# Kernel optimization log

Measured on AMD Instinct MI355X. Metric: run time of the kernel, lower is better.

The kernel has to match this reference:

```python
"""Hybrid decoder layer: parallel DSA-style indexer-selected sparse attention and
FoX-style forgetting attention over the same RMS-normalised input, merged by
per-channel sigmoid gates (Griffin-style) and one output projection, then a
SwiGLU FFN and a gated per-layer input embedding, then a final RMSNorm.

Inputs:  x (BATCH, SEQ, D_MODEL) f32, p (DEPTH, BATCH, SEQ, 256) f32,
         positions (BATCH, SEQ) int32, per-layer parameters stacked on DEPTH.
Output:  (BATCH, SEQ, D_MODEL).
"""
import jax
import jax.numpy as jnp
from jax import lax
import numpy as np

D_MODEL = 2048
BATCH = 2
SEQ = 4096
DEPTH = 1

HEAD_DIM = 128
HA = 8
HA_KV = 2
H_IDX = 16
D_IDX = 64
TOPK_MAX = 256
HB = 8
ROPE_THETA = 500000.0
ROT_A = HEAD_DIM // 4
ROT_IDX = D_IDX // 4
Q_BLOCK = 128
D_FF = -(-8 * D_MODEL // (3 * 256)) * 256
D_PLE = 256
EPS = 1e-6
NEG_INF = float('-inf')

SPLIT_SIZES = (
    HA * HEAD_DIM,
    HA_KV * HEAD_DIM,
    HA_KV * HEAD_DIM,
    H_IDX * D_IDX,
    D_IDX,
    H_IDX,
    HB * HEAD_DIM,
    HB * HEAD_DIM,
    HB * HEAD_DIM,
    HB,
    D_MODEL,
    D_MODEL,
)
N_IN = sum(SPLIT_SIZES)


def rmsnorm(x, g):
    xf = x.astype(jnp.float32)
    xf = xf * lax.rsqrt(jnp.mean(xf * xf, axis=-1, keepdims=True) + EPS)
    return (xf * g.astype(jnp.float32)).astype(x.dtype)


def partial_rope(x, pos, rot):
    half = rot // 2
    inv_freq = ROPE_THETA ** (-jnp.arange(half, dtype=jnp.float32) / half)
    ang = pos.astype(jnp.float32)[:, :, None] * inv_freq
    cos = jnp.cos(ang)[:, :, None, :]
    sin = jnp.sin(ang)[:, :, None, :]
    x1 = x[..., :half].astype(jnp.float32)
    x2 = x[..., half:rot].astype(jnp.float32)
    rotated = jnp.concatenate([x1 * cos - x2 * sin, x2 * cos + x1 * sin], axis=-1).astype(x.dtype)
    return jnp.concatenate([rotated, x[..., rot:]], axis=-1)


def to_blocks(a):
    b, t = a.shape[:2]
    return jnp.moveaxis(a.reshape(b, t // Q_BLOCK, Q_BLOCK, *a.shape[2:]), 1, 0)


def from_blocks(a):
    a = jnp.moveaxis(a, 0, 1)
    return a.reshape(a.shape[0], a.shape[1] * a.shape[2], *a.shape[3:])


def dsa_sparse_attention(q, k, v, q_idx, k_idx, w_idx, top_k):
    t_len = q.shape[1]
    group = HA // HA_KV
    scale = HEAD_DIM ** -0.5
    key_pos = jnp.arange(t_len)
    t_blocks = key_pos.reshape(t_len // Q_BLOCK, Q_BLOCK)
    gather = jax.vmap(lambda table, idx: table[idx])

    def block(args):
        qb, qib, wib, tb = args
        nb = qb.shape[0]
        dots = jnp.einsum('bqhd,bsd->bqhs', qib, k_idx).astype(jnp.float32)
        score = jnp.einsum('bqh,bqhs->bqs', wib.astype(jnp.float32), jax.nn.relu(dots))
        causal = key_pos[None, :] <= tb[:, None]
        score = jnp.where(causal[None], score, NEG_INF)
        _, sel = lax.top_k(score, top_k)
        valid = sel <= tb[None, :, None]
        k_sel = gather(k, sel)
        v_sel = gather(v, sel)
        qg = qb.reshape(nb, Q_BLOCK, HA_KV, group, HEAD_DIM)
        logits = jnp.einsum('bqngd,bqsnd->bqngs', qg, k_sel).astype(jnp.float32) * scale
        logits = jnp.where(valid[:, :, None, None, :], logits, NEG_INF)
        prob = jax.nn.softmax(logits, axis=-1).astype(v.dtype)
        out = jnp.einsum('bqngs,bqsnd->bqngd', prob, v_sel)
        return out.reshape(nb, Q_BLOCK, HA * HEAD_DIM)

    out = lax.map(block, (to_blocks(q), to_blocks(q_idx), to_blocks(w_idx), t_blocks))
    return from_blocks(out)


def forgetting_attention(q, k, v, log_fcum):
    t_len = q.shape[1]
    scale = HEAD_DIM ** -0.5
    key_pos = jnp.arange(t_len)
    t_blocks = key_pos.reshape(t_len // Q_BLOCK, Q_BLOCK)
    c_keys = jnp.swapaxes(log_fcum, 1, 2)

    def block(args):
        qb, cb, tb = args
        nb = qb.shape[0]
        logits = jnp.einsum('bqhd,bshd->bhqs', qb, k).astype(jnp.float32) * scale
        logits = logits + jnp.swapaxes(cb, 1, 2)[..., None] - c_keys[:, :, None, :]
        causal = key_pos[None, :] <= tb[:, None]
        logits = jnp.where(causal[None, None], logits, NEG_INF)
        prob = jax.nn.softmax(logits, axis=-1).astype(v.dtype)
        out = jnp.einsum('bhqs,bshd->bqhd', prob, v)
        return out.reshape(nb, Q_BLOCK, HB * HEAD_DIM)

    out = lax.map(block, (to_blocks(q), to_blocks(log_fcum), t_blocks))
    return from_blocks(out)


def setup_inputs(seed: int = 0) -> dict:
    key = jax.random.key(seed)
    ks = jax.random.split(key, 17)
    f32 = jnp.float32

    def normal(k, shape, fan_in):
        return jax.random.normal(k, shape, f32) * fan_in ** -0.5

    def gain(k, shape):
        return 1.0 + 0.05 * jax.random.normal(k, shape, f32)

    wa = HA * HEAD_DIM
    wb = HB * HEAD_DIM
    return {
        'x': jax.random.normal(ks[0], (BATCH, SEQ, D_MODEL), f32),
        'p': jax.random.normal(ks[1], (DEPTH, BATCH, SEQ, D_PLE), f32),
        'positions': jnp.broadcast_to(jnp.arange(SEQ, dtype=jnp.int32), (BATCH, SEQ)),
        'g_mix': gain(ks[2], (DEPTH, D_MODEL)),
        'w_in': normal(ks[3], (DEPTH, D_MODEL, N_IN), D_MODEL),
        'b_f': 1.0 + 0.5 * jax.random.normal(ks[4], (DEPTH, HB), f32),
        'w_o_a': normal(ks[5], (DEPTH, wa, D_MODEL), wa),
        'w_o_b': normal(ks[6], (DEPTH, wb, D_MODEL), wb),
        'w_out': normal(ks[7], (DEPTH, D_MODEL, D_MODEL), D_MODEL),
        'g_ffn': gain(ks[8], (DEPTH, D_MODEL)),
        'w_ffn_gate': normal(ks[9], (DEPTH, D_MODEL, D_FF), D_MODEL),
        'w_ffn_up': normal(ks[10], (DEPTH, D_MODEL, D_FF), D_MODEL),
        'w_ffn_down': normal(ks[11], (DEPTH, D_FF, D_MODEL), D_FF),
        'g_ple': gain(ks[12], (DEPTH, D_MODEL)),
        'w_ple_gate': normal(ks[13], (DEPTH, D_MODEL, D_MODEL), D_MODEL),
        'w_ple_proj': normal(ks[14], (DEPTH, D_PLE, D_MODEL), D_PLE),
        'g_final': gain(ks[15], (D_MODEL,)),
    }


def reference(x, p, positions, g_mix, w_in, b_f, w_o_a, w_o_b, w_out, g_ffn,
              w_ffn_gate, w_ffn_up, w_ffn_down, g_ple, w_ple_gate, w_ple_proj, g_final):
    b, t_len, _ = x.shape
    top_k = min(TOPK_MAX, t_len // 4)
    split_at = [int(s) for s in np.cumsum(SPLIT_SIZES)[:-1]]
    for i in range(DEPTH):
        h = rmsnorm(x, g_mix[i])
        proj = h @ w_in[i]
        (q_a, k_a, v_a, q_i, k_i, w_i, q_b, k_b, v_b, f_b, gate_a, gate_b) = jnp.split(proj, split_at, axis=-1)

        q_a = partial_rope(q_a.reshape(b, t_len, HA, HEAD_DIM), positions, ROT_A)
        k_a = partial_rope(k_a.reshape(b, t_len, HA_KV, HEAD_DIM), positions, ROT_A)
        v_a = v_a.reshape(b, t_len, HA_KV, HEAD_DIM)
        q_i = partial_rope(q_i.reshape(b, t_len, H_IDX, D_IDX), positions, ROT_IDX)
        k_i = partial_rope(k_i[:, :, None, :], positions, ROT_IDX)[:, :, 0, :]
        w_i = w_i * (H_IDX ** -0.5 * D_IDX ** -0.5)
        out_a = dsa_sparse_attention(q_a, k_a, v_a, q_i, k_i, w_i, top_k)

        log_f = jax.nn.log_sigmoid(f_b.astype(jnp.float32) + b_f[i].astype(jnp.float32))
        log_fcum = jnp.cumsum(log_f, axis=1)
        out_b = forgetting_attention(q_b.reshape(b, t_len, HB, HEAD_DIM),
                                     k_b.reshape(b, t_len, HB, HEAD_DIM),
                                     v_b.reshape(b, t_len, HB, HEAD_DIM), log_fcum)

        y_a = out_a @ w_o_a[i]
        y_b = out_b @ w_o_b[i]
        mixed = jax.nn.sigmoid(gate_a) * y_a + jax.nn.sigmoid(gate_b) * y_b
        x = x + mixed @ w_out[i]

        h = rmsnorm(x, g_ffn[i])
        x = x + (jax.nn.silu(h @ w_ffn_gate[i]) * (h @ w_ffn_up[i])) @ w_ffn_down[i]

        h = rmsnorm(x, g_ple[i])
        x = x + jax.nn.sigmoid(h @ w_ple_gate[i]) * (p[i] @ w_ple_proj[i])
    return rmsnorm(x, g_final)
```

## Files before the change

### kernel.hip

```cpp
#include <hip/hip_runtime.h>
#include <hip/hip_cooperative_groups.h>
#include <stdint.h>
#include <cstdio>

#define LAS __attribute__((address_space(3)))
typedef _Float16 h16;
typedef _Float16 h16x8 __attribute__((ext_vector_type(8)));
typedef _Float16 h16x4 __attribute__((ext_vector_type(4)));
typedef _Float16 h16x2 __attribute__((ext_vector_type(2)));
typedef float f32x4 __attribute__((ext_vector_type(4)));
typedef float f32x2 __attribute__((ext_vector_type(2)));
typedef unsigned u32x4 __attribute__((ext_vector_type(4)));
typedef unsigned u32x2 __attribute__((ext_vector_type(2)));
typedef unsigned long long u64;
__device__ __forceinline__ int lane_id() { int r; asm volatile("v_mbcnt_lo_u32_b32 %0, -1, 0\n\tv_mbcnt_hi_u32_b32 %0, -1, %0" : "=v"(r)); return r; }

constexpr int NBATCH = 2, T = 4096, MTOK = NBATCH * T, DM = 2048;
constexpr int HA = 8, HAKV = 2, HIDX = 16, DIDX = 64, HB = 8, HD = 128;
constexpr int N_IN = 9816, N_INP = 9984, DFF = 5632, DPLE = 256, TOPK = 256;
constexpr float EPS = 1e-6f;
constexpr float ATT_SCALE = 0.08838834764831845f;

constexpr size_t MiB = 1u << 20;
constexpr size_t WS_CTL = 0;
constexpr size_t WS_RS = 512 * 1024;
constexpr size_t WS_ROPE = 1 * MiB;
constexpr size_t WS_CB = 3 * MiB;
constexpr size_t WS_LOGF = 3 * MiB + 512 * 1024;
constexpr size_t WS_MASK = 4 * MiB;
constexpr size_t WS_WIN = 8 * MiB;
constexpr size_t WS_OUTA = 8 * MiB, WS_OUTB = 24 * MiB, WS_P16 = 40 * MiB;
constexpr size_t WS_WOA = 47 * MiB, WS_WOB = 51 * MiB, WS_WOUT = 55 * MiB, WS_WGU = 63 * MiB, WS_WDN = 107 * MiB, WS_WPG = 129 * MiB, WS_WPP = 137 * MiB;
constexpr size_t WS_QA = 138 * MiB, WS_KA = 154 * MiB, WS_VA = 158 * MiB, WS_QI = 162 * MiB, WS_KI = 178 * MiB, WS_WI = 179 * MiB;
constexpr size_t WS_QB = 180 * MiB, WS_KB = 196 * MiB, WS_VB = 212 * MiB, WS_SIGA = 228 * MiB, WS_SIGB = 260 * MiB, WS_NBQ = 292 * MiB, WS_END = 296 * MiB;
constexpr size_t WS_MIXED = WS_QB;
constexpr size_t WS_H2 = WS_QA;
constexpr size_t WS_ACT = WS_QB;
constexpr size_t WS_PP = WS_QB;

namespace pg8 {
constexpr int BM = 256, BK = 64, HALF = 128, HTB = HALF * BK * 2, STAGE_BYTES = 8 * HTB, NXCD = 8, WGM = 8;
__host__ __device__ __forceinline__ int lds_byte(int r, int c) { const int st = (r >> 4) * 2 + (c >> 5), rr = r & 15, cc = c & 31, ob = rr * 64 + cc * 2; return st * 1024 + (ob ^ (((ob >> 9) & 1) << 5)); }
__host__ __device__ __forceinline__ void stage_rc(int b, int& R, int& C) { const int st = b / 1024, sb = b % 1024, swz = sb ^ (((sb >> 9) & 1) << 5); R = (st >> 1) * 16 + swz / 64; C = (st & 1) * 32 + (swz % 64) / 2; }
struct Unit { int pm, pn; };
struct Gemm { const h16* A; const h16* Bt; int M, N, K; };
struct StaticOrder {
    int nM, nN, nwg, G, c;
    __host__ __device__ void init(int M, int N, int G_, int c_) { nM = M / BM; nN = N / BM; nwg = nM * nN; G = G_; c = c_; }
    __host__ __device__ bool next(int i, Unit& u) const {
        const long L = (long)i * G + c; if (L >= nwg) return false;
        int wgid = (int)L; { const int q = nwg / NXCD, r = nwg % NXCD, xcd = wgid % NXCD, off = wgid / NXCD; wgid = (xcd < r ? xcd * (q + 1) : r * (q + 1) + (xcd - r) * q) + off; }
        const int nig = WGM * nN, gid = wgid / nig, fm = gid * WGM, gsz = (nM - fm) < WGM ? (nM - fm) : WGM;
        u.pm = fm + ((wgid % nig) % gsz); u.pn = (wgid % nig) / gsz; return true;
    }
};
template <class Epi>
__device__ __forceinline__ void gemm_phase(LAS unsigned char* lds, const Gemm g, const StaticOrder& S, const Epi& E, int wv) {
    int tid = wv * 64 + lane_id(); asm volatile("" : "+v"(tid));
    const int wid = __builtin_amdgcn_readfirstlane(tid >> 6), lane = tid & 63, wr = wid >> 2, wc = wid & 3, fr = lane & 15, fq = lane >> 4;
    const int K = g.K, nt = K / BK;
    unsigned voffA[2];
#pragma unroll
    for (int i = 0; i < 2; ++i) { int R, C; stage_rc(tid * 16 + i * 8192, R, C); voffA[i] = (unsigned)(R * K + C) * 2u; }
    const size_t kstep = (size_t)(BK * 2);
    const size_t hstep = (size_t)HALF * K * 2;
    const size_t tstep = 2 * hstep;
    const unsigned ldsw = (unsigned)wid * 1024u;
    const int aoff = lds_byte(wr * 64 + fr, fq * 8), boff = lds_byte(wc * 32 + fr, fq * 8);
#define PG8_SA(b, h) (((b) * 2 + (h)) * HTB)
#define PG8_SB(b, h) ((4 + (b) * 2 + (h)) * HTB)
#define PG8_STAGE(bufoff, gbase) do { _Pragma("unroll") for (int _i = 0; _i < 2; ++_i) \
        __builtin_amdgcn_global_load_lds((const unsigned*)((const char*)(gbase) + voffA[_i]), (LAS unsigned*)(lds + (bufoff) + ldsw + _i * 8192), 16, 0, 0); } while (0)
#define PG8_LDA(dst, b, h) do { _Pragma("unroll") for (int m = 0; m < 4; ++m) _Pragma("unroll") for (int k = 0; k < 2; ++k) dst[m][k] = *(const LAS h16x8*)(lds + PG8_SA(b, h) + aoff + m * 2048 + k * 1024); } while (0)
#define PG8_LDB(dst, b, h) do { _Pragma("unroll") for (int n = 0; n < 2; ++n) _Pragma("unroll") for (int k = 0; k < 2; ++k) dst[n][k] = *(const LAS h16x8*)(lds + PG8_SB(b, h) + boff + n * 2048 + k * 1024); } while (0)
#define PG8_MMA(ai, bj, At, Bt) do { __builtin_amdgcn_s_setprio(1); _Pragma("unroll") for (int m = 0; m < 4; ++m) _Pragma("unroll") for (int n = 0; n < 2; ++n) _Pragma("unroll") for (int k = 0; k < 2; ++k) \
        acc[ai][bj][m][n] = __builtin_amdgcn_mfma_f32_16x16x32_f16(Bt[n][k], At[m][k], acc[ai][bj][m][n], 0, 0, 0); __builtin_amdgcn_s_setprio(0); } while (0)
#define PG8_WAIT_V(n) asm volatile("s_waitcnt vmcnt(" #n ")" ::: "memory")
#define PG8_WAIT_L(n) asm volatile("s_waitcnt lgkmcnt(" #n ")" ::: "memory")
#define PG8_BAR __builtin_amdgcn_s_barrier()
#define PG8_SCHED __builtin_amdgcn_sched_barrier(0)
    Unit cur, nxt; int ui = 0;
    if (!S.next(0, cur)) return;
    f32x4 acc[2][2][4][2];
#pragma unroll
    for (int a = 0; a < 2; ++a)
#pragma unroll
        for (int b = 0; b < 2; ++b)
#pragma unroll
            for (int m = 0; m < 4; ++m)
#pragma unroll
                for (int n = 0; n < 2; ++n) acc[a][b][m][n] = (f32x4){0.f, 0.f, 0.f, 0.f};
    h16x8 At[4][2], B0[2][2], B1[2][2];
    const char* cA = (const char*)g.A + (size_t)cur.pm * tstep; const char* cB = (const char*)g.Bt + (size_t)cur.pn * tstep;
    PG8_STAGE(PG8_SB(0, 0), cB); PG8_STAGE(PG8_SA(0, 0), cA); PG8_STAGE(PG8_SB(0, 1), cB + hstep); PG8_STAGE(PG8_SA(0, 1), cA + hstep);
    if (wr == 1) PG8_BAR;
    PG8_WAIT_V(4); PG8_BAR;
    PG8_STAGE(PG8_SB(1, 0), cB + kstep); PG8_STAGE(PG8_SA(1, 0), cA + kstep); PG8_STAGE(PG8_SB(1, 1), cB + hstep + kstep);
    PG8_WAIT_V(6); PG8_BAR;
    for (;;) {
        const bool has_next = S.next(ui + 1, nxt);
        const char* nA = has_next ? (const char*)g.A + (size_t)nxt.pm * tstep : cA; const char* nB = has_next ? (const char*)g.Bt + (size_t)nxt.pn * tstep : cB;
        for (int t = 0; t < nt; t += 2) {
            const bool last = (t == nt - 2);
            const char* a1 = cA + (size_t)(t + 1) * kstep;
            const char* a2 = last ? nA : cA + (size_t)(t + 2) * kstep; const char* b2 = last ? nB : cB + (size_t)(t + 2) * kstep;
            const char* a3 = a2 + kstep; const char* b3 = b2 + kstep;
            PG8_LDB(B0, 0, 0); PG8_SCHED; PG8_LDA(At, 0, 0); PG8_STAGE(PG8_SA(1, 1), a1 + hstep);
            PG8_WAIT_L(8); PG8_BAR; PG8_WAIT_L(0); PG8_MMA(0, 0, At, B0); PG8_BAR; PG8_SCHED;
            PG8_LDB(B1, 0, 1); PG8_STAGE(PG8_SB(0, 0), b2);
            PG8_BAR; PG8_WAIT_L(0); PG8_MMA(0, 1, At, B1); PG8_BAR;
            PG8_LDA(At, 0, 1); PG8_STAGE(PG8_SA(0, 0), a2);
            PG8_BAR; PG8_WAIT_L(0); PG8_MMA(1, 0, At, B0); PG8_BAR; PG8_SCHED;
            PG8_STAGE(PG8_SB(0, 1), b2 + hstep);
            PG8_WAIT_V(6); PG8_BAR; PG8_MMA(1, 1, At, B1); PG8_BAR;
            PG8_LDB(B0, 1, 0); PG8_SCHED; PG8_LDA(At, 1, 0); PG8_STAGE(PG8_SA(0, 1), a2 + hstep);
            PG8_WAIT_L(8); PG8_BAR; PG8_WAIT_L(0); PG8_MMA(0, 0, At, B0); PG8_BAR; PG8_SCHED;
            PG8_LDB(B1, 1, 1); PG8_STAGE(PG8_SB(1, 0), b3);
            PG8_BAR; PG8_WAIT_L(0); PG8_MMA(0, 1, At, B1); PG8_BAR;
            PG8_LDA(At, 1, 1); PG8_STAGE(PG8_SA(1, 0), a3);
            PG8_BAR; PG8_WAIT_L(0); PG8_MMA(1, 0, At, B0); PG8_BAR; PG8_SCHED;
            PG8_STAGE(PG8_SB(1, 1), b3 + hstep);
            PG8_WAIT_V(6); PG8_BAR; PG8_MMA(1, 1, At, B1); PG8_BAR;
        }
        E(acc, cur, wr, wc, fr, fq);
        if (!has_next) break;
#pragma unroll
        for (int a = 0; a < 2; ++a)
#pragma unroll
            for (int b = 0; b < 2; ++b)
#pragma unroll
                for (int m = 0; m < 4; ++m)
#pragma unroll
                    for (int n = 0; n < 2; ++n) acc[a][b][m][n] = (f32x4){0.f, 0.f, 0.f, 0.f};
        cur = nxt; cA = nA; cB = nB; ++ui;
    }
    PG8_WAIT_V(0);
    if (wr == 0) PG8_BAR;
    PG8_BAR;
#undef PG8_SA
#undef PG8_SB
#undef PG8_STAGE
#undef PG8_LDA
#undef PG8_LDB
#undef PG8_MMA
#undef PG8_WAIT_V
#undef PG8_WAIT_L
#undef PG8_BAR
#undef PG8_SCHED
}
}
using pg8::Unit;
typedef f32x4 Acc[2][2][4][2];

__device__ __forceinline__ void st4h(h16* p, f32x4 v) { h16x4 o; o[0] = (h16)v[0]; o[1] = (h16)v[1]; o[2] = (h16)v[2]; o[3] = (h16)v[3]; *(h16x4*)p = o; }
__device__ __forceinline__ f32x4 ld4h(const h16* p) { const h16x4 o = *(const h16x4*)p; return (f32x4){(float)o[0], (float)o[1], (float)o[2], (float)o[3]}; }
__device__ __forceinline__ float sigmoidf_(float x) { return __builtin_amdgcn_rcpf(1.0f + __expf(-x)); }
__device__ __forceinline__ float logsigmoidf_(float z) { return fminf(z, 0.f) - __logf(1.0f + __expf(-fabsf(z))); }
__device__ __forceinline__ float wave_sum(float v) {
#pragma unroll
    for (int o = 1; o < 64; o <<= 1) v += __shfl_xor(v, o);
    return v;
}

struct EpiInProj {
    unsigned char* ws; const float* b_f;
    __device__ __forceinline__ void operator()(const Acc& acc, const Unit& u, int wr, int wc, int fr, int fq) const {
        const int pn = u.pn, row0 = u.pm * 256 + wr * 64 + fr;
        const float* ROPE = (const float*)(ws + WS_ROPE);
#pragma unroll
        for (int ai = 0; ai < 2; ++ai)
#pragma unroll
            for (int m = 0; m < 4; ++m) {
                const int row = row0 + ai * 128 + m * 16, b = row >> 12, t = row & 4095;
                const float* rp = ROPE + (size_t)row * 48;
#pragma unroll
                for (int bj = 0; bj < 2; ++bj) {
                    f32x4 v0 = acc[ai][bj][m][0], v1 = acc[ai][bj][m][1];
                    const int d0 = 32 * wc + 4 * fq;
                    if (pn < 6) {
                        size_t off;
                        if (pn < 4) off = WS_QA + (((size_t)(b * HA + pn * 2 + bj) * T + t) * HD) * 2;
                        else off = (pn == 4 ? WS_KA : WS_VA) + (((size_t)(b * HAKV + bj) * T + t) * HD) * 2;
                        h16* dst = (h16*)(ws + off);
                        if (pn < 5 && wc == 0) {
                            const f32x4 c = *(const f32x4*)(rp + 4 * fq), s = *(const f32x4*)(rp + 16 + 4 * fq);
                            const f32x4 y0 = v0 * c - v1 * s, y1 = v1 * c + v0 * s; v0 = y0; v1 = y1;
                        }
                        st4h(dst + d0, v0); st4h(dst + d0 + 16, v1);
                    } else if (pn < 11) {
                        const bool is_q = pn < 10;
                        if (is_q || bj == 0) {
                            if (is_q || wc < 2) {
                                const int dd = 32 * (wc & 1) + 4 * fq;
                                const size_t off = is_q ? WS_QI + ((size_t)row * 1024 + ((pn - 6) * 4 + 2 * bj + (wc >> 1)) * 64) * 2 : WS_KI + ((size_t)row * 64) * 2;
                                h16* dst = (h16*)(ws + off);
                                if ((wc & 1) == 0) {
                                    f32x4 pr;
#pragma unroll
                                    for (int j = 0; j < 4; ++j) pr[j] = __shfl_xor(v0[j], 32);
                                    const f32x4 c = *(const f32x4*)(rp + 32 + 4 * (fq & 1)), s = *(const f32x4*)(rp + 40 + 4 * (fq & 1));
                                    v0 = (fq < 2) ? (v0 * c - pr * s) : (v0 * c + pr * s);
                                }
                                st4h(dst + dd, v0); st4h(dst + dd + 16, v1);
                            } else if (wc == 2) {
                                *(f32x4*)((float*)(ws + WS_WI) + (size_t)row * 16 + 4 * fq) = v0 * 0.03125f;
                                if (fq < 2) { const f32x4 bf = *(const f32x4*)(b_f + 4 * fq); f32x4 o;
#pragma unroll
                                    for (int j = 0; j < 4; ++j) o[j] = logsigmoidf_(v1[j] + bf[j]);
                                    *(f32x4*)((float*)(ws + WS_LOGF) + (size_t)row * 8 + 4 * fq) = o; }
                            }
                        }
                    } else if (pn < 23) {
                        const int q = pn - 11, which = q >> 2, head = (q & 3) * 2 + bj;
                        h16* dst = (h16*)(ws + WS_QB + (size_t)which * (WS_KB - WS_QB)) + ((size_t)(b * HB + head) * T + t) * HD;
                        st4h(dst + d0, v0); st4h(dst + d0 + 16, v1);
                    } else {
                        const int q = pn - 23; const int col = (q & 7) * 256 + 128 * bj + d0;
                        h16* base = (h16*)(ws + WS_SIGA + (size_t)(q >> 3) * (WS_SIGB - WS_SIGA));
#pragma unroll
                        for (int j = 0; j < 4; ++j) { v0[j] = sigmoidf_(v0[j]); v1[j] = sigmoidf_(v1[j]); }
                        st4h(base + (size_t)row * DM + col, v0); st4h(base + (size_t)row * DM + col + 16, v1);
                    }
                }
            }
    }
};
static_assert(WS_VB - WS_KB == WS_KB - WS_QB, "QB/KB/VB equally spaced");
template <bool FIRST> struct EpiGate {
    const h16* SIG; h16* MIXED;
    __device__ __forceinline__ void operator()(const Acc& acc, const Unit& u, int wr, int wc, int fr, int fq) const {
        const int row0 = u.pm * 256 + wr * 64 + fr, col0 = u.pn * 256 + 32 * wc + 4 * fq;
#pragma unroll
        for (int ai = 0; ai < 2; ++ai)
#pragma unroll
            for (int m = 0; m < 4; ++m)
#pragma unroll
                for (int bj = 0; bj < 2; ++bj)
#pragma unroll
                    for (int n = 0; n < 2; ++n) { const size_t off = (size_t)(row0 + ai * 128 + m * 16) * DM + col0 + bj * 128 + n * 16;
                        f32x4 v = ld4h(SIG + off) * acc[ai][bj][m][n]; if (!FIRST) v += ld4h(MIXED + off); st4h(MIXED + off, v); }
    }
};
__device__ __forceinline__ float sumsq4(f32x4 v) { return (v[0] * v[0] + v[1] * v[1]) + (v[2] * v[2] + v[3] * v[3]); }
template <bool BASE_F32> struct EpiResidNorm {
    const float* BASE; h16* XH; float* RS;
    __device__ __forceinline__ void operator()(const Acc& acc, const Unit& u, int wr, int wc, int fr, int fq) const {
        const int row0 = u.pm * 256 + wr * 64 + fr, col0 = u.pn * 256 + 32 * wc + 4 * fq;
#pragma unroll
        for (int ai = 0; ai < 2; ++ai)
#pragma unroll
            for (int m = 0; m < 4; ++m) { const int row = row0 + ai * 128 + m * 16; float ss = 0.f;
#pragma unroll
                for (int bj = 0; bj < 2; ++bj)
#pragma unroll
                    for (int n = 0; n < 2; ++n) { const size_t off = (size_t)row * DM + col0 + bj * 128 + n * 16;
                        const f32x4 v = (BASE_F32 ? *(const f32x4*)(BASE + off) : ld4h(XH + off)) + acc[ai][bj][m][n]; st4h(XH + off, v); ss += sumsq4(v); }
                ss += __shfl_xor(ss, 16); ss += __shfl_xor(ss, 32);
                if (fq == 0) atomicAdd(RS + row, ss); }
    }
};
struct EpiSwiGLU {
    h16* ACT; const float* RS;
    __device__ __forceinline__ void operator()(const Acc& acc, const Unit& u, int wr, int wc, int fr, int fq) const {
        const int row0 = u.pm * 256 + wr * 64 + fr;
#pragma unroll
        for (int ai = 0; ai < 2; ++ai)
#pragma unroll
            for (int m = 0; m < 4; ++m) { const int row = row0 + ai * 128 + m * 16; const float r = __builtin_amdgcn_rsqf(RS[row] * (1.0f / DM) + EPS);
#pragma unroll
                for (int bj = 0; bj < 2; ++bj) { const f32x4 g = acc[ai][bj][m][0] * r, uu = acc[ai][bj][m][1] * r; f32x4 o;
#pragma unroll
                    for (int j = 0; j < 4; ++j) o[j] = g[j] * sigmoidf_(g[j]) * uu[j];
                    st4h(ACT + (size_t)row * DFF + 16 * (u.pn * 8 + bj * 4 + wc) + 4 * fq, o); } }
    }
};
struct EpiStoreH {
    h16* O; int ldc;
    __device__ __forceinline__ void operator()(const Acc& acc, const Unit& u, int wr, int wc, int fr, int fq) const {
        const int row0 = u.pm * 256 + wr * 64 + fr, col0 = u.pn * 256 + 32 * wc + 4 * fq;
#pragma unroll
        for (int ai = 0; ai < 2; ++ai)
#pragma unroll
            for (int m = 0; m < 4; ++m)
#pragma unroll
                for (int bj = 0; bj < 2; ++bj)
#pragma unroll
                    for (int n = 0; n < 2; ++n) st4h(O + (size_t)(row0 + ai * 128 + m * 16) * ldc + col0 + bj * 128 + n * 16, acc[ai][bj][m][n]);
    }
};
struct EpiPLE {
    const h16* PP; const h16* XI; h16* XO; const float* RSIN; float* RSOUT;
    __device__ __forceinline__ void operator()(const Acc& acc, const Unit& u, int wr, int wc, int fr, int fq) const {
        const int row0 = u.pm * 256 + wr * 64 + fr, col0 = u.pn * 256 + 32 * wc + 4 * fq;
#pragma unroll
        for (int ai = 0; ai < 2; ++ai)
#pragma unroll
            for (int m = 0; m < 4; ++m) { const int row = row0 + ai * 128 + m * 16; const float r = __builtin_amdgcn_rsqf(RSIN[row] * (1.0f / DM) + EPS); float ss = 0.f;
#pragma unroll
                for (int bj = 0; bj < 2; ++bj)
#pragma unroll
                    for (int n = 0; n < 2; ++n) { const size_t off = (size_t)row * DM + col0 + bj * 128 + n * 16;
                        const f32x4 a = acc[ai][bj][m][n] * r, pp = ld4h(PP + off); f32x4 x = ld4h(XI + off);
#pragma unroll
                        for (int j = 0; j < 4; ++j) x[j] += sigmoidf_(a[j]) * pp[j];
                        st4h(XO + off, x); ss += sumsq4(x); }
                ss += __shfl_xor(ss, 16); ss += __shfl_xor(ss, 32);
                if (fq == 0) atomicAdd(RSOUT + row, ss); }
    }
};

__device__ __forceinline__ int map_in(int p) {
    if (p < 2560) return p;
    if (p < 2816) { const int c = p - 2560; if (c < 64) return 2560 + c; if (c < 80) return 2624 + (c - 64); if (c < 88) return 5712 + (c - 80); return -1; }
    const int q = p - 2816; if (q < 3072) return 2640 + q; return 5720 + (q - 3072);
}
template <int MODE>
__device__ __forceinline__ const float* tr_src(const float* W0, const float* W1, int Nsrc, int n) {
    if (MODE == 0) return n < Nsrc ? W0 + n : nullptr;
    if (MODE == 1) { const int c = map_in(n); return c >= 0 ? W0 + c : nullptr; }
    return (((n >> 4) & 1) ? W1 : W0) + 16 * (n >> 5) + (n & 15);
}
template <int MODE>
__device__ __forceinline__ void ph_transpose(const float* W0, const float* W1, const float* gk, int K, int Nsrc, h16* WT, int Nphys, LAS float* scr, int gw, int NGW, int lane) {
    const int nblk = Nphys / 32, nitems = (K / 64) * nblk;
    const int lr = lane >> 3, lc = (lane & 7) * 4;
    f32x4 cur[8], nxt[8];
    int item = gw;
    if (item < nitems) { const int kb = item / nblk, nb = item % nblk; const float* src = tr_src<MODE>(W0, W1, Nsrc, 32 * nb + lc);
#pragma unroll
        for (int i = 0; i < 8; ++i) cur[i] = src ? *(const f32x4*)(src + (size_t)(64 * kb + lr + 8 * i) * Nsrc) : (f32x4){0.f, 0.f, 0.f, 0.f}; }
    for (; item < nitems; item += NGW) {
        const int kb = item / nblk, nb = item % nblk, k0 = 64 * kb, n0 = 32 * nb;
        const int itn = item + NGW;
        if (itn < nitems) { const int kbn = itn / nblk, nbn = itn % nblk; const float* src = tr_src<MODE>(W0, W1, Nsrc, 32 * nbn + lc);
#pragma unroll
            for (int i = 0; i < 8; ++i) nxt[i] = src ? *(const f32x4*)(src + (size_t)(64 * kbn + lr + 8 * i) * Nsrc) : (f32x4){0.f, 0.f, 0.f, 0.f}; }
#pragma unroll
        for (int i = 0; i < 8; ++i) { LAS float* d = scr + (lr + 8 * i) * 33 + lc; const float gg = gk ? gk[k0 + lr + 8 * i] : 1.0f; d[0] = cur[i][0] * gg; d[1] = cur[i][1] * gg; d[2] = cur[i][2] * gg; d[3] = cur[i][3] * gg; }
// ... 385 lines not shown
#define SWRITE_HV(bf) do { *(s16x8*)(V_lds + (bf) * SHM_V + vst0) = S.st_v0; *(s16x8*)(V_lds + (bf) * SHM_V + vst1) = S.st_v1; } while (0)
#define SWRITE_H(bf) do { SWRITE_HV(bf); SWRITE_HK(bf); } while (0)
__device__ __forceinline__ void prime(const BlockRef& cur, char* lds, Seam& S, int wv) {
    int tid = wv * 64 + lane_id(); asm volatile("" : "+v"(tid));
    const int wid = __builtin_amdgcn_readfirstlane(tid >> 6), lane = tid & 63, r32 = lane & 31, hi = lane >> 5;
    const int sr = tid >> 4, sc = (tid & 15) * 8, kws = KSWZ(sr, sc * 2); char* K_lds = lds + 2 * SHM_V;
    const unsigned st_off = (unsigned)(sr * D + sc) * 2u, q_off = (unsigned)((wid * QBLK + r32) * D + hi * 8) * 2u;
#pragma unroll
    for (int d0 = 0; d0 < 8; ++d0) S.qr[d0] = LD16(cur.Q + d0 * 32, q_off);
    SLOAD_H(cur.K, cur.V, 0); VMW(); SWRITE_HK(0);
    __syncthreads();
}
template <bool MIXB>
__device__ __forceinline__ void block(const BlockRef& cur, const BlockRef& nxt, char* lds, Seam& S, int wv) {
    int tid = wv * 64 + lane_id(); asm volatile("" : "+v"(tid));
    const int wid = __builtin_amdgcn_readfirstlane(tid >> 6), lane = tid & 63, r32 = lane & 31, hi = lane >> 5;
    const int NT = cur.P0 / KVBLK + 4;
    const int qlo = cur.P0 + wid * QBLK, qm = qlo + r32 - 4 * hi;
    char* V_lds = lds; char* K_lds = lds + 2 * SHM_V;
    float* wsf = (float*)(lds + 2 * SHM_V + 2 * SHM_K) + wid * 64; float* li_l = wsf, * al_l = wsf + 32;
    float m_reg = -1e30f, l_reg = 0; f32x16 o[4] = {};
    const int sr = tid >> 4, sc = (tid & 15) * 8, vst0 = v_st(sr, sc), vst1 = v_st(32 + sr, sc), kws = KSWZ(sr, sc * 2);
    const int vb0 = (int)(uintptr_t)V_lds + v_rd_base(lane);
    const unsigned st_off = (unsigned)(sr * D + sc) * 2u, q_off = (unsigned)((wid * QBLK + r32) * D + hi * 8) * 2u;
    const unsigned nb_off = (unsigned)hi * 16u, mk_off = (unsigned)(wid * QBLK + r32) * 512u;
    const char* Kh = cur.K; const char* Vh = cur.V;
    const char* bias_l = lds + LDS_NEED;
    if (MIXB) { const float nbref = *(const float*)(cur.NBQ + (size_t)(cur.P0 + QB - 1) * 4);
        for (int i = tid; i < cur.P0 + QB; i += NW * 64) ((float*)bias_l)[i] = ((const float*)cur.NBQ)[i] - nbref;
        __syncthreads(); }
#define RESC(a) do { if (__any((a) < 1.f)) { if (hi == 0) al_l[r32] = (a); asm volatile("s_waitcnt lgkmcnt(0)" ::: "memory");              \
                     for (int d_ = 0; d_ < 4; ++d_) for (int r = 0; r < 16; ++r) o[d_][r] *= al_l[crow(r, hi)]; } } while (0)
#define KBASE(t) ((t) * KVBLK)
#define PINIT(P0_, P1_, t) do { if (MIXB) { const char* nb_ = bias_l + KBASE(t) * 4 + nb_off; _Pragma("unroll") for (int g_ = 0; g_ < 4; ++g_) { \
            const f32x4 b0_ = *(const f32x4*)(nb_ + 32 * g_), b1_ = *(const f32x4*)(nb_ + 128 + 32 * g_); \
            _Pragma("unroll") for (int j_ = 0; j_ < 4; ++j_) { P0_[4 * g_ + j_] = b0_[j_]; P1_[4 * g_ + j_] = b1_[j_]; } } } else { P0_ = f32x16{}; P1_ = f32x16{}; } } while (0)
#define MKW(t) (*(const u64*)(cur.MK + (size_t)(t) * 8 + mk_off))
#define MASKT(P0_, P1_, t, MW_) do { if (MIXB) { const int kb_ = KBASE(t); if (kb_ + KVBLK - 1 > qlo) mask_causal(P0_, P1_, qm - kb_); } else mask_bits(P0_, P1_, MW_, hi); } while (0)
    f32x16 pA0, pA1, pB0, pB1; float mnA, mnB, alA, alB; s16x8 pa0, pa1, pa2, pa3;
    u64 mwA = 0, mwB = 0;
    if (!MIXB) { mwA = MKW(0); if (NT > 1) mwB = MKW(1); }
    PINIT(pA0, pA1, 0);
    if (NT > 1) PINIT(pB0, pB1, 1);
    SWRITE_HV(0); SBAR();
    if (NT > 1) SLOAD_H(Kh, Vh, KBASE(1));
    SBAR(); qkt<0>(pA0, pA1, K_lds, r32, hi, S.qr);
    MASKT(pA0, pA1, 0, mwA); if (!MIXB) { if (NT > 2) mwA = MKW(2); }
    partialSM(pA0, pA1, m_reg, mnA, alA);
    if (NT > 1) { VMW(); SWRITE_H(1); }
    __syncthreads();
#define HALF_STEP(PX0, PX1, mnX, alX, MWX, PY0, PY1, alY, t, KB, VB, SB) do {                                               \
        SBAR(); qkt<KB>(PX0, PX1, K_lds, r32, hi, S.qr);                                                                      \
        finishSM(PY0, PY1, alY, l_reg, pa0, pa1, pa2, pa3); SBAR();                                                           \
        if ((t) + 1 < NT) { PINIT(PY0, PY1, (t) + 1); SLOAD_H(Kh, Vh, KBASE((t) + 1)); SBAR(); }                             \
        pv_tile<VB>(o, vb0, pa0, pa1, pa2, pa3); MASKT(PX0, PX1, (t), MWX); if (!MIXB) { if ((t) + 2 < NT) MWX = MKW((t) + 2); } \
        partialSM(PX0, PX1, m_reg, mnX, alX);                                                                                 \
        __syncthreads();                                                                                                      \
        if ((t) + 1 < NT) { VMW(); SWRITE_H(SB); }                                                                            \
        RESC(alX); __syncthreads(); } while (0)
    for (int t = 1; t + 1 < NT; t += 2) {
        HALF_STEP(pB0, pB1, mnB, alB, mwB, pA0, pA1, alA, t, 1, 0, 0);
        HALF_STEP(pA0, pA1, mnA, alA, mwA, pB0, pB1, alB, t + 1, 0, 1, 1);
    }
    const bool even = (NT & 1) == 0;
    if (even) { SBAR(); qkt<1>(pB0, pB1, K_lds, r32, hi, S.qr); SBAR(); }
    SLOAD_H(nxt.K, nxt.V, 0); SBAR();
#pragma unroll
    for (int d0 = 0; d0 < 8; ++d0) S.qr[d0] = LD16(nxt.Q + d0 * 32, q_off);
    SBAR();
    finishSM(pA0, pA1, alA, l_reg, pa0, pa1, pa2, pa3); SBAR();
    pv_tile<0>(o, vb0, pa0, pa1, pa2, pa3);
    if (even) { MASKT(pB0, pB1, NT - 1, mwB); partialSM(pB0, pB1, m_reg, mnB, alB); __syncthreads(); RESC(alB);
        finishSM(pB0, pB1, alB, l_reg, pa0, pa1, pa2, pa3); SBAR(); pv_tile<1>(o, vb0, pa0, pa1, pa2, pa3); }
    SBAR(); VMWN(8); SWRITE_HK(0); SBAR();
    if (hi == 0) li_l[r32] = l_reg; asm volatile("s_waitcnt lgkmcnt(0)" ::: "memory");
    float rli[16];
#pragma unroll
    for (int r = 0; r < 16; ++r) rli[r] = __builtin_amdgcn_rcpf(li_l[crow(r, hi)]);
    const unsigned o_off = (unsigned)((wid * QBLK + 4 * hi) * 1024 + r32) * 2u;
#pragma unroll
    for (int r = 0; r < 16; ++r) {
#pragma unroll
        for (int d0 = 0; d0 < 4; ++d0) { const float v = o[d0][r] * rli[r];
            const float vn = __shfl_xor(v, 1);
            if ((r32 & 1) == 0) *(unsigned*)(cur.O + (size_t)(((r & 3) + 8 * (r >> 2)) * 2048 + d0 * 64) + o_off) = cvtpk(v, vn); } }
    __syncthreads();
#undef RESC
#undef KBASE
#undef PINIT
#undef MKW
#undef MASKT
#undef HALF_STEP
}
#undef LD16
#undef VMW
// ... 201 lines not shown
```

Before: 1.517 ms.

## Permute B rows at staging for 8-wide epilogue stores, fold masks into init

```diff
diff --git a/kernel.hip b/kernel.hip
--- a/kernel.hip
+++ b/kernel.hip
@@ -39,8 +39,9 @@
 constexpr size_t WS_PP = WS_QB;
 
 namespace pg8 {
-constexpr int BM = 256, BK = 64, HALF = 128, HTB = HALF * BK * 2, STAGE_BYTES = 8 * HTB, NXCD = 8, WGM = 8;
+constexpr int BM = 256, BK = 64, HALF = 128, HTB = HALF * BK * 2, STAGE_BYTES = 8 * HTB, NXCD = 8, WGM = 4;
 __host__ __device__ __forceinline__ int lds_byte(int r, int c) { const int st = (r >> 4) * 2 + (c >> 5), rr = r & 15, cc = c & 31, ob = rr * 64 + cc * 2; return st * 1024 + (ob ^ (((ob >> 9) & 1) << 5)); }
+__host__ __device__ __forceinline__ int perm32(int rho) { const int n = rho >> 4, i = rho & 15; return 8 * (i >> 2) + 4 * n + (i & 3); }
 __host__ __device__ __forceinline__ void stage_rc(int b, int& R, int& C) { const int st = b / 1024, sb = b % 1024, swz = sb ^ (((sb >> 9) & 1) << 5); R = (st >> 1) * 16 + swz / 64; C = (st & 1) * 32 + (swz % 64) / 2; }
 struct Unit { int pm, pn; };
 struct Gemm { const h16* A; const h16* Bt; int M, N, K; };
@@ -59,9 +60,9 @@
     int tid = wv * 64 + lane_id(); asm volatile("" : "+v"(tid));
     const int wid = __builtin_amdgcn_readfirstlane(tid >> 6), lane = tid & 63, wr = wid >> 2, wc = wid & 3, fr = lane & 15, fq = lane >> 4;
     const int K = g.K, nt = K / BK;
-    unsigned voffA[2];
-#pragma unroll
-    for (int i = 0; i < 2; ++i) { int R, C; stage_rc(tid * 16 + i * 8192, R, C); voffA[i] = (unsigned)(R * K + C) * 2u; }
+    unsigned voffA[2], voffBp[2];
+#pragma unroll
+    for (int i = 0; i < 2; ++i) { int R, C; stage_rc(tid * 16 + i * 8192, R, C); voffA[i] = (unsigned)(R * K + C) * 2u; voffBp[i] = (unsigned)(((R & ~31) + perm32(R & 31)) * K + C) * 2u; }
     const size_t kstep = (size_t)(BK * 2);
     const size_t hstep = (size_t)HALF * K * 2;
     const size_t tstep = 2 * hstep;
@@ -71,6 +72,8 @@
 #define PG8_SB(b, h) ((4 + (b) * 2 + (h)) * HTB)
 #define PG8_STAGE(bufoff, gbase) do { _Pragma("unroll") for (int _i = 0; _i < 2; ++_i) \
         __builtin_amdgcn_global_load_lds((const unsigned*)((const char*)(gbase) + voffA[_i]), (LAS unsigned*)(lds + (bufoff) + ldsw + _i * 8192), 16, 0, 0); } while (0)
+#define PG8_STAGEB(bufoff, gbase, pf) do { _Pragma("unroll") for (int _i = 0; _i < 2; ++_i) \
+        __builtin_amdgcn_global_load_lds((const unsigned*)((const char*)(gbase) + ((pf) ? voffBp[_i] : voffA[_i])), (LAS unsigned*)(lds + (bufoff) + ldsw + _i * 8192), 16, 0, 0); } while (0)
 #define PG8_LDA(dst, b, h) do { _Pragma("unroll") for (int m = 0; m < 4; ++m) _Pragma("unroll") for (int k = 0; k < 2; ++k) dst[m][k] = *(const LAS h16x8*)(lds + PG8_SA(b, h) + aoff + m * 2048 + k * 1024); } while (0)
 #define PG8_LDB(dst, b, h) do { _Pragma("unroll") for (int n = 0; n < 2; ++n) _Pragma("unroll") for (int k = 0; k < 2; ++k) dst[n][k] = *(const LAS h16x8*)(lds + PG8_SB(b, h) + boff + n * 2048 + k * 1024); } while (0)
 #define PG8_MMA(ai, bj, At, Bt) do { __builtin_amdgcn_s_setprio(1); _Pragma("unroll") for (int m = 0; m < 4; ++m) _Pragma("unroll") for (int n = 0; n < 2; ++n) _Pragma("unroll") for (int k = 0; k < 2; ++k) \
@@ -92,34 +95,37 @@
                 for (int n = 0; n < 2; ++n) acc[a][b][m][n] = (f32x4){0.f, 0.f, 0.f, 0.f};
     h16x8 At[4][2], B0[2][2], B1[2][2];
     const char* cA = (const char*)g.A + (size_t)cur.pm * tstep; const char* cB = (const char*)g.Bt + (size_t)cur.pn * tstep;
-    PG8_STAGE(PG8_SB(0, 0), cB); PG8_STAGE(PG8_SA(0, 0), cA); PG8_STAGE(PG8_SB(0, 1), cB + hstep); PG8_STAGE(PG8_SA(0, 1), cA + hstep);
+    bool pfc = Epi::perm(cur.pn);
+    PG8_STAGEB(PG8_SB(0, 0), cB, pfc); PG8_STAGE(PG8_SA(0, 0), cA); PG8_STAGEB(PG8_SB(0, 1), cB + hstep, pfc); PG8_STAGE(PG8_SA(0, 1), cA + hstep);
     if (wr == 1) PG8_BAR;
     PG8_WAIT_V(4); PG8_BAR;
-    PG8_STAGE(PG8_SB(1, 0), cB + kstep); PG8_STAGE(PG8_SA(1, 0), cA + kstep); PG8_STAGE(PG8_SB(1, 1), cB + hstep + kstep);
+    PG8_STAGEB(PG8_SB(1, 0), cB + kstep, pfc); PG8_STAGE(PG8_SA(1, 0), cA + kstep); PG8_STAGEB(PG8_SB(1, 1), cB + hstep + kstep, pfc);
     PG8_WAIT_V(6); PG8_BAR;
     for (;;) {
         const bool has_next = S.next(ui + 1, nxt);
         const char* nA = has_next ? (const char*)g.A + (size_t)nxt.pm * tstep : cA; const char* nB = has_next ? (const char*)g.Bt + (size_t)nxt.pn * tstep : cB;
+        const bool pfn = has_next ? Epi::perm(nxt.pn) : pfc;
         for (int t = 0; t < nt; t += 2) {
             const bool last = (t == nt - 2);
             const char* a1 = cA + (size_t)(t + 1) * kstep;
             const char* a2 = last ? nA : cA + (size_t)(t + 2) * kstep; const char* b2 = last ? nB : cB + (size_t)(t + 2) * kstep;
             const char* a3 = a2 + kstep; const char* b3 = b2 + kstep;
+            const bool pf2 = last ? pfn : pfc;
             PG8_LDB(B0, 0, 0); PG8_SCHED; PG8_LDA(At, 0, 0); PG8_STAGE(PG8_SA(1, 1), a1 + hstep);
             PG8_WAIT_L(8); PG8_BAR; PG8_WAIT_L(0); PG8_MMA(0, 0, At, B0); PG8_BAR; PG8_SCHED;
-            PG8_LDB(B1, 0, 1); PG8_STAGE(PG8_SB(0, 0), b2);
+            PG8_LDB(B1, 0, 1); PG8_STAGEB(PG8_SB(0, 0), b2, pf2);
             PG8_BAR; PG8_WAIT_L(0); PG8_MMA(0, 1, At, B1); PG8_BAR;
             PG8_LDA(At, 0, 1); PG8_STAGE(PG8_SA(0, 0), a2);
             PG8_BAR; PG8_WAIT_L(0); PG8_MMA(1, 0, At, B0); PG8_BAR; PG8_SCHED;
-            PG8_STAGE(PG8_SB(0, 1), b2 + hstep);
+            PG8_STAGEB(PG8_SB(0, 1), b2 + hstep, pf2);
             PG8_WAIT_V(6); PG8_BAR; PG8_MMA(1, 1, At, B1); PG8_BAR;
             PG8_LDB(B0, 1, 0); PG8_SCHED; PG8_LDA(At, 1, 0); PG8_STAGE(PG8_SA(0, 1), a2 + hstep);
             PG8_WAIT_L(8); PG8_BAR; PG8_WAIT_L(0); PG8_MMA(0, 0, At, B0); PG8_BAR; PG8_SCHED;
-            PG8_LDB(B1, 1, 1); PG8_STAGE(PG8_SB(1, 0), b3);
+            PG8_LDB(B1, 1, 1); PG8_STAGEB(PG8_SB(1, 0), b3, pf2);
             PG8_BAR; PG8_WAIT_L(0); PG8_MMA(0, 1, At, B1); PG8_BAR;
             PG8_LDA(At, 1, 1); PG8_STAGE(PG8_SA(1, 0), a3);
             PG8_BAR; PG8_WAIT_L(0); PG8_MMA(1, 0, At, B0); PG8_BAR; PG8_SCHED;
-            PG8_STAGE(PG8_SB(1, 1), b3 + hstep);
+            PG8_STAGEB(PG8_SB(1, 1), b3 + hstep, pf2);
             PG8_WAIT_V(6); PG8_BAR; PG8_MMA(1, 1, At, B1); PG8_BAR;
         }
         E(acc, cur, wr, wc, fr, fq);
@@ -132,7 +138,7 @@
                 for (int m = 0; m < 4; ++m)
 #pragma unroll
                     for (int n = 0; n < 2; ++n) acc[a][b][m][n] = (f32x4){0.f, 0.f, 0.f, 0.f};
-        cur = nxt; cA = nA; cB = nB; ++ui;
+        cur = nxt; cA = nA; cB = nB; pfc = pfn; ++ui;
     }
     PG8_WAIT_V(0);
     if (wr == 0) PG8_BAR;
@@ -140,6 +146,7 @@
 #undef PG8_SA
 #undef PG8_SB
 #undef PG8_STAGE
+#undef PG8_STAGEB
 #undef PG8_LDA
 #undef PG8_LDB
 #undef PG8_MMA
@@ -153,6 +160,8 @@
 typedef f32x4 Acc[2][2][4][2];
 
 __device__ __forceinline__ void st4h(h16* p, f32x4 v) { h16x4 o; o[0] = (h16)v[0]; o[1] = (h16)v[1]; o[2] = (h16)v[2]; o[3] = (h16)v[3]; *(h16x4*)p = o; }
+__device__ __forceinline__ void st8h(h16* p, f32x4 a, f32x4 b) { h16x8 o; o[0] = (h16)a[0]; o[1] = (h16)a[1]; o[2] = (h16)a[2]; o[3] = (h16)a[3]; o[4] = (h16)b[0]; o[5] = (h16)b[1]; o[6] = (h16)b[2]; o[7] = (h16)b[3]; *(h16x8*)p = o; }
+__device__ __forceinline__ void ld8h(const h16* p, f32x4& a, f32x4& b) { const h16x8 o = *(const h16x8*)p; a = (f32x4){(float)o[0], (float)o[1], (float)o[2], (float)o[3]}; b = (f32x4){(float)o[4], (float)o[5], (float)o[6], (float)o[7]}; }
 __device__ __forceinline__ f32x4 ld4h(const h16* p) { const h16x4 o = *(const h16x4*)p; return (f32x4){(float)o[0], (float)o[1], (float)o[2], (float)o[3]}; }
 __device__ __forceinline__ float sigmoidf_(float x) { return __builtin_amdgcn_rcpf(1.0f + __expf(-x)); }
 __device__ __forceinline__ float logsigmoidf_(float z) { return fminf(z, 0.f) - __logf(1.0f + __expf(-fabsf(z))); }
@@ -163,6 +172,7 @@
 }
 
 struct EpiInProj {
+    static __device__ __forceinline__ bool perm(int pn) { return pn == 5 || pn >= 11; }
     unsigned char* ws; const float* b_f;
     __device__ __forceinline__ void operator()(const Acc& acc, const Unit& u, int wr, int wc, int fr, int fq) const {
         const int pn = u.pn, row0 = u.pm * 256 + wr * 64 + fr;
@@ -177,6 +187,7 @@
                 for (int bj = 0; bj < 2; ++bj) {
                     f32x4 v0 = acc[ai][bj][m][0], v1 = acc[ai][bj][m][1];
                     const int d0 = 32 * wc + 4 * fq;
+                    const int d8 = 32 * wc + 8 * fq;
                     if (pn < 6) {
                         size_t off;
                         if (pn < 4) off = WS_QA + (((size_t)(b * HA + pn * 2 + bj) * T + t) * HD) * 2;
@@ -186,7 +197,7 @@
                             const f32x4 c = *(const f32x4*)(rp + 4 * fq), s = *(const f32x4*)(rp + 16 + 4 * fq);
                             const f32x4 y0 = v0 * c - v1 * s, y1 = v1 * c + v0 * s; v0 = y0; v1 = y1;
                         }
-                        st4h(dst + d0, v0); st4h(dst + d0 + 16, v1);
+                        if (pn == 5) st8h(dst + d8, v0, v1); else { st4h(dst + d0, v0); st4h(dst + d0 + 16, v1); }
                     } else if (pn < 11) {
                         const bool is_q = pn < 10;
                         if (is_q || bj == 0) {
@@ -213,13 +224,13 @@
                     } else if (pn < 23) {
                         const int q = pn - 11, which = q >> 2, head = (q & 3) * 2 + bj;
                         h16* dst = (h16*)(ws + WS_QB + (size_t)which * (WS_KB - WS_QB)) + ((size_t)(b * HB + head) * T + t) * HD;
-                        st4h(dst + d0, v0); st4h(dst + d0 + 16, v1);
+                        st8h(dst + d8, v0, v1);
                     } else {
-                        const int q = pn - 23; const int col = (q & 7) * 256 + 128 * bj + d0;
+                        const int q = pn - 23; const int col = (q & 7) * 256 + 128 * bj + d8;
                         h16* base = (h16*)(ws + WS_SIGA + (size_t)(q >> 3) * (WS_SIGB - WS_SIGA));
 #pragma unroll
                         for (int j = 0; j < 4; ++j) { v0[j] = sigmoidf_(v0[j]); v1[j] = sigmoidf_(v1[j]); }
-                        st4h(base + (size_t)row * DM + col, v0); st4h(base + (size_t)row * DM + col + 16, v1);
+                        st8h(base + (size_t)row * DM + col, v0, v1);
                     }
                 }
             }
@@ -227,39 +238,41 @@
 };
 static_assert(WS_VB - WS_KB == WS_KB - WS_QB, "QB/KB/VB equally spaced");
 template <bool FIRST> struct EpiGate {
+    static __device__ __forceinline__ bool perm(int) { return true; }
     const h16* SIG; h16* MIXED;
     __device__ __forceinline__ void operator()(const Acc& acc, const Unit& u, int wr, int wc, int fr, int fq) const {
-        const int row0 = u.pm * 256 + wr * 64 + fr, col0 = u.pn * 256 + 32 * wc + 4 * fq;
+        const int row0 = u.pm * 256 + wr * 64 + fr, col0 = u.pn * 256 + 32 * wc + 8 * fq;
 #pragma unroll
         for (int ai = 0; ai < 2; ++ai)
 #pragma unroll
             for (int m = 0; m < 4; ++m)
 #pragma unroll
-                for (int bj = 0; bj < 2; ++bj)
-#pragma unroll
-                    for (int n = 0; n < 2; ++n) { const size_t off = (size_t)(row0 + ai * 128 + m * 16) * DM + col0 + bj * 128 + n * 16;
-                        f32x4 v = ld4h(SIG + off) * acc[ai][bj][m][n]; if (!FIRST) v += ld4h(MIXED + off); st4h(MIXED + off, v); }
+                for (int bj = 0; bj < 2; ++bj) { const size_t off = (size_t)(row0 + ai * 128 + m * 16) * DM + col0 + bj * 128;
+                    f32x4 s0, s1; ld8h(SIG + off, s0, s1); f32x4 v0 = s0 * acc[ai][bj][m][0], v1 = s1 * acc[ai][bj][m][1];
+                    if (!FIRST) { f32x4 m0, m1; ld8h(MIXED + off, m0, m1); v0 += m0; v1 += m1; }
+                    st8h(MIXED + off, v0, v1); }
     }
 };
 __device__ __forceinline__ float sumsq4(f32x4 v) { return (v[0] * v[0] + v[1] * v[1]) + (v[2] * v[2] + v[3] * v[3]); }
 template <bool BASE_F32> struct EpiResidNorm {
+    static __device__ __forceinline__ bool perm(int) { return true; }
     const float* BASE; h16* XH; float* RS;
     __device__ __forceinline__ void operator()(const Acc& acc, const Unit& u, int wr, int wc, int fr, int fq) const {
-        const int row0 = u.pm * 256 + wr * 64 + fr, col0 = u.pn * 256 + 32 * wc + 4 * fq;
+        const int row0 = u.pm * 256 + wr * 64 + fr, col0 = u.pn * 256 + 32 * wc + 8 * fq;
 #pragma unroll
         for (int ai = 0; ai < 2; ++ai)
 #pragma unroll
             for (int m = 0; m < 4; ++m) { const int row = row0 + ai * 128 + m * 16; float ss = 0.f;
 #pragma unroll
-                for (int bj = 0; bj < 2; ++bj)
-#pragma unroll
-                    for (int n = 0; n < 2; ++n) { const size_t off = (size_t)row * DM + col0 + bj * 128 + n * 16;
-                        const f32x4 v = (BASE_F32 ? *(const f32x4*)(BASE + off) : ld4h(XH + off)) + acc[ai][bj][m][n]; st4h(XH + off, v); ss += sumsq4(v); }
+                for (int bj = 0; bj < 2; ++bj) { const size_t off = (size_t)row * DM + col0 + bj * 128;
+                    f32x4 b0, b1; if (BASE_F32) { b0 = *(const f32x4*)(BASE + off); b1 = *(const f32x4*)(BASE + off + 4); } else ld8h(XH + off, b0, b1);
+                    const f32x4 v0 = b0 + acc[ai][bj][m][0], v1 = b1 + acc[ai][bj][m][1]; st8h(XH + off, v0, v1); ss += sumsq4(v0) + sumsq4(v1); }
                 ss += __shfl_xor(ss, 16); ss += __shfl_xor(ss, 32);
                 if (fq == 0) atomicAdd(RS + row, ss); }
     }
 };
 struct EpiSwiGLU {
+    static __device__ __forceinline__ bool perm(int) { return false; }
     h16* ACT; const float* RS;
     __device__ __forceinline__ void operator()(const Acc& acc, const Unit& u, int wr, int wc, int fr, int fq) const {
         const int row0 = u.pm * 256 + wr * 64 + fr;
@@ -275,35 +288,33 @@
     }
 };
 struct EpiStoreH {
+    static __device__ __forceinline__ bool perm(int) { return true; }
     h16* O; int ldc;
     __device__ __forceinline__ void operator()(const Acc& acc, const Unit& u, int wr, int wc, int fr, int fq) const {
-        const int row0 = u.pm * 256 + wr * 64 + fr, col0 = u.pn * 256 + 32 * wc + 4 * fq;
+        const int row0 = u.pm * 256 + wr * 64 + fr, col0 = u.pn * 256 + 32 * wc + 8 * fq;
 #pragma unroll
         for (int ai = 0; ai < 2; ++ai)
 #pragma unroll
             for (int m = 0; m < 4; ++m)
 #pragma unroll
-                for (int bj = 0; bj < 2; ++bj)
-#pragma unroll
-                    for (int n = 0; n < 2; ++n) st4h(O + (size_t)(row0 + ai * 128 + m * 16) * ldc + col0 + bj * 128 + n * 16, acc[ai][bj][m][n]);
+                for (int bj = 0; bj < 2; ++bj) st8h(O + (size_t)(row0 + ai * 128 + m * 16) * ldc + col0 + bj * 128, acc[ai][bj][m][0], acc[ai][bj][m][1]);
     }
 };
 struct EpiPLE {
+    static __device__ __forceinline__ bool perm(int) { return true; }
     const h16* PP; const h16* XI; h16* XO; const float* RSIN; float* RSOUT;
     __device__ __forceinline__ void operator()(const Acc& acc, const Unit& u, int wr, int wc, int fr, int fq) const {
-        const int row0 = u.pm * 256 + wr * 64 + fr, col0 = u.pn * 256 + 32 * wc + 4 * fq;
+        const int row0 = u.pm * 256 + wr * 64 + fr, col0 = u.pn * 256 + 32 * wc + 8 * fq;
 #pragma unroll
         for (int ai = 0; ai < 2; ++ai)
 #pragma unroll
             for (int m = 0; m < 4; ++m) { const int row = row0 + ai * 128 + m * 16; const float r = __builtin_amdgcn_rsqf(RSIN[row] * (1.0f / DM) + EPS); float ss = 0.f;
 #pragma unroll
-                for (int bj = 0; bj < 2; ++bj)
-#pragma unroll
-                    for (int n = 0; n < 2; ++n) { const size_t off = (size_t)row * DM + col0 + bj * 128 + n * 16;
-                        const f32x4 a = acc[ai][bj][m][n] * r, pp = ld4h(PP + off); f32x4 x = ld4h(XI + off);
-#pragma unroll
-                        for (int j = 0; j < 4; ++j) x[j] += sigmoidf_(a[j]) * pp[j];
-                        st4h(XO + off, x); ss += sumsq4(x); }
+                for (int bj = 0; bj < 2; ++bj) { const size_t off = (size_t)row * DM + col0 + bj * 128;
+                    const f32x4 a0 = acc[ai][bj][m][0] * r, a1 = acc[ai][bj][m][1] * r; f32x4 p0, p1, x0, x1; ld8h(PP + off, p0, p1); ld8h(XI + off, x0, x1);
+#pragma unroll
+                    for (int j = 0; j < 4; ++j) { x0[j] += sigmoidf_(a0[j]) * p0[j]; x1[j] += sigmoidf_(a1[j]) * p1[j]; }
+                    st8h(XO + off, x0, x1); ss += sumsq4(x0) + sumsq4(x1); }
                 ss += __shfl_xor(ss, 16); ss += __shfl_xor(ss, 32);
                 if (fq == 0) atomicAdd(RSOUT + row, ss); }
     }
@@ -755,35 +766,37 @@
 #define RESC(a) do { if (__any((a) < 1.f)) { if (hi == 0) al_l[r32] = (a); asm volatile("s_waitcnt lgkmcnt(0)" ::: "memory");              \
                      for (int d_ = 0; d_ < 4; ++d_) for (int r = 0; r < 16; ++r) o[d_][r] *= al_l[crow(r, hi)]; } } while (0)
 #define KBASE(t) ((t) * KVBLK)
-#define PINIT(P0_, P1_, t) do { if (MIXB) { const char* nb_ = bias_l + KBASE(t) * 4 + nb_off; _Pragma("unroll") for (int g_ = 0; g_ < 4; ++g_) { \
+#define MKW(t) (*(const u64*)(cur.MK + (size_t)(t) * 8 + mk_off))
+#define PINIT(P0_, P1_, t, MW_) do { if (MIXB) { const char* nb_ = bias_l + KBASE(t) * 4 + nb_off; _Pragma("unroll") for (int g_ = 0; g_ < 4; ++g_) { \
             const f32x4 b0_ = *(const f32x4*)(nb_ + 32 * g_), b1_ = *(const f32x4*)(nb_ + 128 + 32 * g_); \
-            _Pragma("unroll") for (int j_ = 0; j_ < 4; ++j_) { P0_[4 * g_ + j_] = b0_[j_]; P1_[4 * g_ + j_] = b1_[j_]; } } } else { P0_ = f32x16{}; P1_ = f32x16{}; } } while (0)
-#define MKW(t) (*(const u64*)(cur.MK + (size_t)(t) * 8 + mk_off))
-#define MASKT(P0_, P1_, t, MW_) do { if (MIXB) { const int kb_ = KBASE(t); if (kb_ + KVBLK - 1 > qlo) mask_causal(P0_, P1_, qm - kb_); } else mask_bits(P0_, P1_, MW_, hi); } while (0)
+            _Pragma("unroll") for (int j_ = 0; j_ < 4; ++j_) { P0_[4 * g_ + j_] = b0_[j_]; P1_[4 * g_ + j_] = b1_[j_]; } } } else { const u64 w_ = (MW_); const unsigned lo_ = (unsigned)w_ >> (4 * hi), up_ = (unsigned)(w_ >> 32) >> (4 * hi); \
+            _Pragma("unroll") for (int r_ = 0; r_ < 16; ++r_) { const int c_ = (r_ & 3) + 8 * (r_ >> 2); \
+                P0_[r_] = __uint_as_float((((lo_ >> c_) & 1u) - 1u) & 0xff800000u); P1_[r_] = __uint_as_float((((up_ >> c_) & 1u) - 1u) & 0xff800000u); } } } while (0)
+#define MASKT(P0_, P1_, t, MW_) do { if (MIXB) { const int kb_ = KBASE(t); if (kb_ + KVBLK - 1 > qlo) mask_causal(P0_, P1_, qm - kb_); } } while (0)
     f32x16 pA0, pA1, pB0, pB1; float mnA, mnB, alA, alB; s16x8 pa0, pa1, pa2, pa3;
     u64 mwA = 0, mwB = 0;
     if (!MIXB) { mwA = MKW(0); if (NT > 1) mwB = MKW(1); }
-    PINIT(pA0, pA1, 0);
-    if (NT > 1) PINIT(pB0, pB1, 1);
+    PINIT(pA0, pA1, 0, mwA); if (!MIXB) { if (NT > 2) mwA = MKW(2); }
+    if (NT > 1) { PINIT(pB0, pB1, 1, mwB); if (!MIXB) { if (NT > 3) mwB = MKW(3); } }
     SWRITE_HV(0); SBAR();
     if (NT > 1) SLOAD_H(Kh, Vh, KBASE(1));
     SBAR(); qkt<0>(pA0, pA1, K_lds, r32, hi, S.qr);
-    MASKT(pA0, pA1, 0, mwA); if (!MIXB) { if (NT > 2) mwA = MKW(2); }
+    MASKT(pA0, pA1, 0, mwA);
     partialSM(pA0, pA1, m_reg, mnA, alA);
     if (NT > 1) { VMW(); SWRITE_H(1); }
     __syncthreads();
-#define HALF_STEP(PX0, PX1, mnX, alX, MWX, PY0, PY1, alY, t, KB, VB, SB) do {                                               \
+#define HALF_STEP(PX0, PX1, mnX, alX, MWX, PY0, PY1, alY, MWY, t, KB, VB, SB) do {                                               \
         SBAR(); qkt<KB>(PX0, PX1, K_lds, r32, hi, S.qr);                                                                      \
         finishSM(PY0, PY1, alY, l_reg, pa0, pa1, pa2, pa3); SBAR();                                                           \
-        if ((t) + 1 < NT) { PINIT(PY0, PY1, (t) + 1); SLOAD_H(Kh, Vh, KBASE((t) + 1)); SBAR(); }                             \
-        pv_tile<VB>(o, vb0, pa0, pa1, pa2, pa3); MASKT(PX0, PX1, (t), MWX); if (!MIXB) { if ((t) + 2 < NT) MWX = MKW((t) + 2); } \
+        if ((t) + 1 < NT) { PINIT(PY0, PY1, (t) + 1, MWY); if (!MIXB) { if ((t) + 3 < NT) MWY = MKW((t) + 3); } SLOAD_H(Kh, Vh, KBASE((t) + 1)); SBAR(); }                             \
+        pv_tile<VB>(o, vb0, pa0, pa1, pa2, pa3); MASKT(PX0, PX1, (t), MWX); \
         partialSM(PX0, PX1, m_reg, mnX, alX);                                                                                 \
         __syncthreads();                                                                                                      \
         if ((t) + 1 < NT) { VMW(); SWRITE_H(SB); }                                                                            \
         RESC(alX); __syncthreads(); } while (0)
     for (int t = 1; t + 1 < NT; t += 2) {
-        HALF_STEP(pB0, pB1, mnB, alB, mwB, pA0, pA1, alA, t, 1, 0, 0);
-        HALF_STEP(pA0, pA1, mnA, alA, mwA, pB0, pB1, alB, t + 1, 0, 1, 1);
+        HALF_STEP(pB0, pB1, mnB, alB, mwB, pA0, pA1, alA, mwA, t, 1, 0, 0);
+        HALF_STEP(pA0, pA1, mnA, alA, mwA, pB0, pB1, alB, mwB, t + 1, 0, 1, 1);
     }
     const bool even = (NT & 1) == 0;
     if (even) { SBAR(); qkt<1>(pB0, pB1, K_lds, r32, hi, S.qr); SBAR(); }
```

Result: faster. 1.485 ms (-2.1%).
